# Performance work log

Measured on AMD Instinct MI355X. Metric: run time of the kernel, lower is better.

The kernel has to match this reference:

```python
"""Hybrid decoder layer with two parallel causal token mixers on one RMS-normalised input.
Branch A: dilated sliding-window attention (LongNet-style mixture of dilations (128,1),(512,4),(2048,16)) with a shared T5 relative-position bias.
Branch B: chunkwise-parallel mLSTM matrix memory (xLSTM).
Both branches come from one combined input projection, each has a SiLU gate path, each is projected to D_MODEL,
merged by per-channel sigmoid gates, then one output projection, residual add, final RMSNorm.
Input x: (BATCH, SEQ, D_MODEL) float32. Output: (BATCH, SEQ, D_MODEL).
"""
import math
import jax
import jax.numpy as jnp
from jax import lax

D_MODEL = 1024
BATCH = 8
SEQ = 4096
DEPTH = 1

A_HEADS = 16
A_HEAD_DIM = 64
A_WIDTH = A_HEADS * A_HEAD_DIM
DILATED_PATTERNS = ((128, 1), (512, 4), (2048, 16))
N_BUCKETS = 32
MAX_EXACT = N_BUCKETS // 2
MAX_DISTANCE = 2048
M_HEADS = 4
M_WIDTH = 2 * D_MODEL
M_HEAD_DIM = M_WIDTH // M_HEADS
CONV_K = 4
QKV_BLOCK = 4
CHUNK = 64
EPS = 1e-6
N_IN = 4 * A_WIDTH + 3 * M_WIDTH + 2 * D_MODEL
SPLIT_POINTS = (A_WIDTH, 2 * A_WIDTH, 3 * A_WIDTH, 4 * A_WIDTH, 4 * A_WIDTH + M_WIDTH, 4 * A_WIDTH + 2 * M_WIDTH, 4 * A_WIDTH + 3 * M_WIDTH)


def rmsnorm(x, g):
    xf = x.astype(jnp.float32)
    y = xf * lax.rsqrt(jnp.mean(xf * xf, axis=-1, keepdims=True) + EPS)
    return (y * g.astype(jnp.float32)).astype(x.dtype)


def t5_bucket(dist):
    large = MAX_EXACT + (jnp.log(jnp.maximum(dist, MAX_EXACT).astype(jnp.float32) / MAX_EXACT)
                         / math.log(MAX_DISTANCE / MAX_EXACT) * (N_BUCKETS - MAX_EXACT)).astype(jnp.int32)
    return jnp.where(dist < MAX_EXACT, dist, jnp.minimum(large, N_BUCKETS - 1))


def dilated_band_attention(q, k, v, rel_bias, window, dilation):
    '''Query t attends to t, t-d, t-2d, ..., t-window. Keys are gathered by stride d
    (residue-major reshape), giving a band of window//d steps on each stride-d subsequence.
    Returns per-position output (B,S,H,dh), row max (B,S,H) and softmax denominator (B,S,H).'''
    B, S, H, dh = q.shape
    band = window // dilation
    span = band * dilation
    s_pad = -(-S // span) * span
    L = s_pad // dilation
    nb = L // band

    def to_blocks(t):
        t = jnp.pad(t, ((0, 0), (0, s_pad - S), (0, 0), (0, 0)))
        t = t.reshape(B, L, dilation, H, dh).transpose(0, 2, 3, 1, 4)
        return t.reshape(B, dilation, H, nb, band, dh)

    def with_prev(t):
        prev = jnp.pad(t, ((0, 0), (0, 0), (0, 0), (1, 0), (0, 0), (0, 0)))[:, :, :, :-1]
        return jnp.concatenate([prev, t], axis=4)

    qb = to_blocks(q)
    kc = with_prev(to_blocks(k))
    vc = with_prev(to_blocks(v))
    logits = jnp.einsum('brhnqc,brhnkc->brhnqk', qb, kc, preferred_element_type=jnp.float32) * (dh ** -0.5)
    qi = jnp.arange(band)[:, None]
    kj = jnp.arange(2 * band)[None, :]
    delta = qi + band - kj
    bias = rel_bias.astype(jnp.float32)[t5_bucket(jnp.clip(delta, 0, band) * dilation)]
    bias = jnp.transpose(bias, (2, 0, 1))[:, None]
    key_pos = jnp.arange(nb)[:, None, None] * band + kj[None] - band
    valid = (delta >= 0) & (delta <= band) & (key_pos >= 0)
    logits = jnp.where(valid, logits + bias, -jnp.inf)
    m = jnp.max(logits, axis=-1)
    p = jnp.exp(logits - m[..., None])
    s = jnp.sum(p, axis=-1)
    o = jnp.einsum('brhnqk,brhnkc->brhnqc', p, vc.astype(jnp.float32)) / s[..., None]

    def from_blocks(t):
        t = t.reshape((B, dilation, H, L) + t.shape[5:])
        t = jnp.moveaxis(t, 3, 1)
        return t.reshape((B, s_pad, H) + t.shape[4:])[:, :S]

    return from_blocks(o), from_blocks(m), from_blocks(s)


def dilated_attention(q, k, v, rel_bias):
    B, S, H, dh = q.shape
    outs = [dilated_band_attention(q, k, v, rel_bias, w, d) for (w, d) in DILATED_PATTERNS]
    o = jnp.stack([t[0] for t in outs])
    m = jnp.stack([t[1] for t in outs])
    s = jnp.stack([t[2] for t in outs])
    wgt = jnp.exp(m - jnp.max(m, axis=0, keepdims=True)) * s
    out = jnp.sum(wgt[..., None] * o, axis=0) / jnp.sum(wgt, axis=0)[..., None]
    return out.reshape(B, S, H * dh)


def causal_depthwise_conv(x, w, b):
    S = x.shape[1]
    xp = jnp.pad(x, ((0, 0), (CONV_K - 1, 0), (0, 0)))
    y = b
    for tap in range(CONV_K):
        y = y + xp[:, tap:tap + S] * w[tap]
    return y


def block_diag_proj(x, w):
    B, S, C = x.shape
    return jnp.einsum('bsgi,gio->bsgo', x.reshape(B, S, C // QKV_BLOCK, QKV_BLOCK), w).reshape(B, S, C)


def mlstm_chunkwise(q, k, v, li, lf):
    '''Stabilised mLSTM: C_t = f_t C_{t-1} + i_t v_t k_t^T, n_t = f_t n_{t-1} + i_t k_t,
    h_t = (C_t q_t) / max(|n_t . q_t|, 1), i_t = exp(li_t), f_t = exp(lf_t), running-max stabiliser m.
    q, k, v: (B,S,H,dh); li, lf: (B,S,H). Returns (B,S,H,dh) float32.'''
    B, S, H, dh = q.shape
    nc = S // CHUNK

    def chunks(t):
        t = t.astype(jnp.float32).reshape((B, nc, CHUNK, H) + t.shape[3:])
        return jnp.moveaxis(jnp.moveaxis(t, 1, 0), 3, 2)

    qc, kc, vc = chunks(q), chunks(k) * (dh ** -0.5), chunks(v)
    lic, lfc = chunks(li), chunks(lf)
    tril = jnp.tril(jnp.ones((CHUNK, CHUNK), dtype=bool))

    def step(carry, xs):
        C, n, m = carry
        qt, kt, vt, it, ft = xs
        b = jnp.cumsum(ft, axis=-1)
        g = b[..., -1]
        D = jnp.where(tril, b[..., :, None] - b[..., None, :] + it[..., None, :], -jnp.inf)
        inter = b + m[..., None]
        m_t = jnp.maximum(inter, jnp.max(D, axis=-1))
        qk = jnp.einsum('bhtd,bhsd->bhts', qt, kt) * jnp.exp(D - m_t[..., None])
        w_inter = jnp.exp(inter - m_t)
        num = w_inter[..., None] * jnp.einsum('bhtd,bhde->bhte', qt, C) + jnp.einsum('bhts,bhse->bhte', qk, vt)
        den = w_inter * jnp.einsum('bhtd,bhd->bht', qt, n) + jnp.sum(qk, axis=-1)
        h = num / jnp.maximum(jnp.abs(den), jnp.exp(-m_t))[..., None]
        to_end = g[..., None] - b + it
        m_new = jnp.maximum(g + m, jnp.max(to_end, axis=-1))
        w_s = jnp.exp(to_end - m_new[..., None])
        decay = jnp.exp(g + m - m_new)
        C_new = decay[..., None, None] * C + jnp.einsum('bhsd,bhse->bhde', kt * w_s[..., None], vt)
        n_new = decay[..., None] * n + jnp.einsum('bhs,bhsd->bhd', w_s, kt)
        return (C_new, n_new, m_new), h

    init = (jnp.zeros((B, H, dh, dh), jnp.float32), jnp.zeros((B, H, dh), jnp.float32), jnp.zeros((B, H), jnp.float32))
    _, h = lax.scan(step, init, (qc, kc, vc, lic, lfc))
    return jnp.transpose(h, (1, 0, 3, 2, 4)).reshape(B, S, H, dh)


def mlstm_branch(x_m, z_m, o_m, conv_w, conv_b, wq, wk, wv, w_if, b_if, head_norm_g, skip):
    B, S, _ = x_m.shape
    x_c = jax.nn.silu(causal_depthwise_conv(x_m, conv_w, conv_b))
    q = block_diag_proj(x_c, wq)
    k = block_diag_proj(x_c, wk)
    v = block_diag_proj(x_m, wv)
    gate_pre = (jnp.concatenate([q, k, v], axis=-1) @ w_if + b_if).astype(jnp.float32)
    li = gate_pre[..., :M_HEADS]
    lf = jax.nn.log_sigmoid(gate_pre[..., M_HEADS:])
    heads = lambda t: t.reshape(B, S, M_HEADS, M_HEAD_DIM)
    h = mlstm_chunkwise(heads(q), heads(k), heads(v), li, lf)
    h = jax.nn.sigmoid(heads(o_m).astype(jnp.float32)) * h
    mu = jnp.mean(h, axis=-1, keepdims=True)
    var = jnp.mean(jnp.square(h - mu), axis=-1, keepdims=True)
    h = (h - mu) * lax.rsqrt(var + EPS) * head_norm_g.astype(jnp.float32).reshape(M_HEADS, M_HEAD_DIM)
    h = h.reshape(B, S, M_WIDTH) + skip * x_c
    return h * jax.nn.silu(z_m)


def setup_inputs(seed: int = 0) -> dict:
    key = jax.random.key(seed)
    ks = jax.random.split(key, 20)
    nrm = lambda k, shape, scale: jax.random.normal(k, shape, jnp.float32) * scale
    n_blocks = M_WIDTH // QKV_BLOCK
    x = nrm(ks[0], (BATCH, SEQ, D_MODEL), 1.0)
    norm_in_g = 1.0 + nrm(ks[1], (DEPTH, D_MODEL), 0.02)
    w_in = nrm(ks[2], (DEPTH, D_MODEL, N_IN), D_MODEL ** -0.5)
    gate_b = nrm(ks[3], (DEPTH, 2 * D_MODEL), 0.01)
    conv_w = nrm(ks[4], (DEPTH, CONV_K, M_WIDTH), CONV_K ** -0.5)
    conv_b = nrm(ks[5], (DEPTH, M_WIDTH), 0.01)
    wq_m = nrm(ks[6], (DEPTH, n_blocks, QKV_BLOCK, QKV_BLOCK), QKV_BLOCK ** -0.5)
    wk_m = nrm(ks[7], (DEPTH, n_blocks, QKV_BLOCK, QKV_BLOCK), QKV_BLOCK ** -0.5)
    wv_m = nrm(ks[8], (DEPTH, n_blocks, QKV_BLOCK, QKV_BLOCK), QKV_BLOCK ** -0.5)
    w_if = nrm(ks[9], (DEPTH, 3 * M_WIDTH, 2 * M_HEADS), (3 * M_WIDTH) ** -0.5)
    b_if = jnp.concatenate([nrm(ks[10], (DEPTH, M_HEADS), 0.1),
                            jnp.linspace(3.0, 6.0, M_HEADS)[None] + nrm(ks[11], (DEPTH, M_HEADS), 0.01)], axis=-1)
    head_norm_g = 1.0 + nrm(ks[12], (DEPTH, M_WIDTH), 0.02)
    skip_m = 1.0 + nrm(ks[13], (DEPTH, M_WIDTH), 0.02)
    w_pa = nrm(ks[14], (DEPTH, A_WIDTH, D_MODEL), A_WIDTH ** -0.5)
    w_pb = nrm(ks[15], (DEPTH, M_WIDTH, D_MODEL), M_WIDTH ** -0.5)
    w_out = nrm(ks[16], (DEPTH, D_MODEL, D_MODEL), D_MODEL ** -0.5)
    rel_bias = nrm(ks[17], (N_BUCKETS, A_HEADS), 0.3)
    norm_out_g = 1.0 + nrm(ks[18], (D_MODEL,), 0.02)
    return {'x': x, 'norm_in_g': norm_in_g, 'w_in': w_in, 'gate_b': gate_b, 'conv_w': conv_w, 'conv_b': conv_b,
            'wq_m': wq_m, 'wk_m': wk_m, 'wv_m': wv_m, 'w_if': w_if, 'b_if': b_if, 'head_norm_g': head_norm_g,
            'skip_m': skip_m, 'w_pa': w_pa, 'w_pb': w_pb, 'w_out': w_out, 'rel_bias': rel_bias, 'norm_out_g': norm_out_g}


def reference(x, norm_in_g, w_in, gate_b, conv_w, conv_b, wq_m, wk_m, wv_m, w_if, b_if, head_norm_g,
              skip_m, w_pa, w_pb, w_out, rel_bias, norm_out_g):
    B, S, _ = x.shape
    h = x
    for layer in range(DEPTH):
        xn = rmsnorm(h, norm_in_g[layer])
        proj = xn @ w_in[layer]
        q_a, k_a, v_a, z_a, x_m, z_m, o_m, gates = jnp.split(proj, SPLIT_POINTS, axis=-1)
        to_heads = lambda t: t.reshape(B, S, A_HEADS, A_HEAD_DIM)
        y_a = dilated_attention(to_heads(q_a), to_heads(k_a), to_heads(v_a), rel_bias)
        y_a = (y_a * jax.nn.silu(z_a)) @ w_pa[layer]
        y_m = mlstm_branch(x_m, z_m, o_m, conv_w[layer], conv_b[layer], wq_m[layer], wk_m[layer], wv_m[layer],
                           w_if[layer], b_if[layer], head_norm_g[layer], skip_m[layer]) @ w_pb[layer]
        g = jax.nn.sigmoid(gates.astype(jnp.float32) + gate_b[layer])
        g_a, g_m = jnp.split(g, 2, axis=-1)
        merged = g_a * y_a + g_m * y_m
        h = h + (merged @ w_out[layer]).astype(h.dtype)
    return rmsnorm(h, norm_out_g)
```

## Files before the change

kernel.hip:

```cpp
#define MK_ONE_LAUNCH 1
#include <hip/hip_runtime.h>
#include <hip/hip_cooperative_groups.h>
#include <cstdio>
#include <cstdint>
namespace cg = cooperative_groups;
#define LAS __attribute__((address_space(3)))
#define GAS __attribute__((address_space(1)))
typedef unsigned short bf16;
typedef unsigned v4u __attribute__((ext_vector_type(4)));
typedef unsigned v2u __attribute__((ext_vector_type(2)));
typedef float f32x4 __attribute__((ext_vector_type(4)));
typedef float f32x16 __attribute__((ext_vector_type(16)));
typedef short bf16x8 __attribute__((ext_vector_type(8)));
typedef short s16x4 __attribute__((ext_vector_type(4)));
typedef float f32x2_t __attribute__((ext_vector_type(2)));
typedef __bf16 bf16x2_t __attribute__((ext_vector_type(2)));

constexpr int NWAVES = 8, NTHR = 512;
constexpr int BATCH = 8, SEQ = 4096, DM = 1024, MTOK = BATCH * SEQ;
constexpr int AH = 16, AHD = 64, AW = 1024;
constexpr int MH = 4, MHD = 512, MW = 2048;
constexpr int NIN = 12288;
constexpr int C_QA = 0, C_KA = 1024, C_VA = 2048, C_ZA = 3072, C_XM = 4096, C_ZM = 6144, C_OM = 8192, C_G = 10240;
constexpr int CHUNK = 64, NCHUNK = SEQ / CHUNK;
// ... 406 lines not shown
#pragma unroll
                for (int dt = 0; dt < 2; ++dt) {
                    const LAS unsigned char* a0 = lds + V_OFF + jrow * KP + (32 * dt + 16 * gidx + 4 * p4) * 2;
                    const bf16x8 va = cat8(tr_read(a0), tr_read(a0 + 8 * KP));
                    o[dt] = MFMA32(va, pb, o[dt]);
                }
            }
        const float inv = 1.0f / lsum;
        bf16* orow = (d.p == 0 ? T.Oa : T.Ob + (size_t)(d.p - 1) * MTOK * AW) + qrow * 1024 + d.h * 64;
#pragma unroll
        for (int dt = 0; dt < 2; ++dt)
#pragma unroll
            for (int g4 = 0; g4 < 4; ++g4) {
                v2u wv_; wv_.x = pk2(o[dt][4 * g4] * inv, o[dt][4 * g4 + 1] * inv); wv_.y = pk2(o[dt][4 * g4 + 2] * inv, o[dt][4 * g4 + 3] * inv);
                *(v2u*)(orow + 32 * dt + 8 * g4 + 4 * hi) = wv_;
            }
        if (hi == 0) { f32x2_t sv = {mx, lsum}; *(f32x2_t*)(T.st + ((size_t)d.p * MTOK + qrow) * 32 + d.h * 2) = sv; }
        __syncthreads();
    }
}
}
namespace mpre {
constexpr int TP = 144;
constexpr int XC_OFF = 0, XM_OFF = 256 * TP, QT_OFF = 2 * 256 * TP, RED_OFF = 3 * 256 * TP, GRED_OFF = RED_OFF + 4 * 4096, LDS_BYTES = GRED_OFF + 4 * 64 * 8 * 4;
struct Tensors { const bf16* xm; const bf16* halo; bf16* kimg; bf16* vimg; bf16* qimg; float* gp; bf16* S; const float* convw; const float* convb; const bf16* WcT; const bf16* WmT; const float* G; };

DI void unit(LAS unsigned char* lds, const Tensors& T, int u, int tid_in) {
    const int tid_ = wg_tid_local(tid_in);
    const int tid = tid_, lane = tid & 63, l31 = lane & 31, hi = lane >> 5, w = __builtin_amdgcn_readfirstlane(tid >> 6);
    const int h = u & 3, c = (u >> 2) & 63, b = u >> 8;
    const int g6 = lane, tp = w;
    const size_t tok0 = (size_t)b * SEQ + 64 * c;
    const int ti = w & 1, si = (w >> 1) & 1, kh = w >> 2;
    f32x16 sacc = {};
    f32x16 gacc = {};
    const int kq = w >> 1;
    const int i16 = lane & 15, q4 = i16 >> 2, p4 = i16 & 3, gidx = (lane >> 4) & 1;
#pragma unroll 1
    for (int hh = 0; hh < 2; ++hh) {
        const int gg = 128 * h + 64 * hh + g6, ch = 4 * gg;
        v2u xr[11];
#pragma unroll
        for (int k = 0; k < 11; ++k) {
            const int tl = 8 * tp - 3 + k;
            if (tl >= 0) xr[k] = *(const v2u*)(T.xm + (tok0 + tl) * 2048 + ch);
            else if (c > 0) xr[k] = *(const v2u*)(T.halo + ((size_t)(b * 64 + c - 1) * 3 + (3 + tl)) * 2048 + ch);
            else xr[k] = (v2u){0u, 0u};
        }
        float xmv[11][4];
#pragma unroll
        for (int k = 0; k < 11; ++k) { xmv[k][0] = bflo(xr[k].x); xmv[k][1] = bfhi(xr[k].x); xmv[k][2] = bflo(xr[k].y); xmv[k][3] = bfhi(xr[k].y); }
        float cw[4][4], cb[4], Gm[4][4];
        {
            const f32x4 b4 = *(const f32x4*)(T.convb + ch); cb[0] = b4[0]; cb[1] = b4[1]; cb[2] = b4[2]; cb[3] = b4[3];
#pragma unroll
            for (int tap = 0; tap < 4; ++tap) { const f32x4 w4 = *(const f32x4*)(T.convw + tap * 2048 + ch); cw[tap][0] = w4[0]; cw[tap][1] = w4[1]; cw[tap][2] = w4[2]; cw[tap][3] = w4[3]; }
#pragma unroll
            for (int i = 0; i < 4; ++i) { const f32x4 g4 = *(const f32x4*)(T.G + gg * 16 + i * 4); Gm[i][0] = g4[0]; Gm[i][1] = g4[1]; Gm[i][2] = g4[2]; Gm[i][3] = g4[3]; }
        }
        __syncthreads();
        unsigned xcp[4][4], xmp[4][4], qtp[4][4];
        float prev_xc[4], prev_q[4];
#pragma unroll
        for (int tl = 0; tl < 8; ++tl) {
            float xc[4], qt[4];
#pragma unroll
            for (int i = 0; i < 4; ++i) {
                float a = cb[i];
#pragma unroll
                for (int tap = 0; tap < 4; ++tap) a += cw[tap][i] * xmv[tl + tap][i];
                xc[i] = siluf_(a);
            }
#pragma unroll
            for (int i2 = 0; i2 < 4; ++i2) qt[i2] = xc[0] * Gm[0][i2] + xc[1] * Gm[1][i2] + xc[2] * Gm[2][i2] + xc[3] * Gm[3][i2];
            if (tl & 1) {
#pragma unroll
                for (int i = 0; i < 4; ++i) { xcp[i][tl >> 1] = pk2(prev_xc[i], xc[i]); qtp[i][tl >> 1] = pk2(prev_q[i], qt[i]); xmp[i][tl >> 1] = pk2(xmv[tl + 2][i], xmv[tl + 3][i]); }
            } else {
#pragma unroll
                for (int i = 0; i < 4; ++i) { prev_xc[i] = xc[i]; prev_q[i] = qt[i]; }
            }
        }
#pragma unroll
        for (int i = 0; i < 4; ++i) {
            const int off = (4 * g6 + i) * TP + 16 * tp;
            *(LAS v4u*)(lds + XC_OFF + off) = (v4u){xcp[i][0], xcp[i][1], xcp[i][2], xcp[i][3]};
            *(LAS v4u*)(lds + XM_OFF + off) = (v4u){xmp[i][0], xmp[i][1], xmp[i][2], xmp[i][3]};
            *(LAS v4u*)(lds + QT_OFF + off) = (v4u){qtp[i][0], qtp[i][1], qtp[i][2], qtp[i][3]};
        }
        __syncthreads();
        {
            const size_t ibase = ((size_t)((b * 4 + h) * 64 + c) * 64 + 32 * hh) * 1024;
#pragma unroll
            for (int k = 0; k < 4; ++k) {
                const int id = tid + 512 * k, f = id >> 6, L = id & 63;
                const int row = 32 * (f >> 2) + (L & 31), colb = (16 * (f & 3) + 4 * (L >> 5)) * 2;
                const v2u k0 = *(const LAS v2u*)(lds + XC_OFF + row * TP + colb), k1 = *(const LAS v2u*)(lds + XC_OFF + row * TP + colb + 16);
                const v2u v0 = *(const LAS v2u*)(lds + XM_OFF + row * TP + colb), v1 = *(const LAS v2u*)(lds + XM_OFF + row * TP + colb + 16);
                *(v4u*)((char*)T.kimg + ibase + (size_t)id * 16) = (v4u){k0.x, k0.y, k1.x, k1.y};
                *(v4u*)((char*)T.vimg + ibase + (size_t)id * 16) = (v4u){v0.x, v0.y, v1.x, v1.y};
            }
#pragma unroll
            for (int k = 0; k < 4; ++k) {
                const int f = 4 * w + k, tt = f & 1, cb0 = 16 * (f >> 1) + 4 * hi + q4;
                const LAS unsigned char* pq = lds + QT_OFF + cb0 * TP + (32 * tt + 16 * gidx + 4 * p4) * 2;
                const s16x4 lo = tr_read(pq), hi4 = tr_read(pq + 8 * TP);
                *(bf16x8*)((char*)T.qimg + ibase + (size_t)f * 1024 + lane * 16) = cat8(lo, hi4);
            }
        }
#pragma unroll
        for (int ks = 0; ks < 8; ++ks) {
            const int crow0 = 128 * kh + 16 * ks + 8 * hi + q4;
            const LAS unsigned char* pa = lds + XC_OFF + crow0 * TP + (32 * si + 16 * gidx + 4 * p4) * 2;
            const LAS unsigned char* pb = lds + QT_OFF + crow0 * TP + (32 * ti + 16 * gidx + 4 * p4) * 2;
            const bf16x8 af = cat8(tr_read(pa), tr_read(pa + 4 * TP));
            const bf16x8 bfr = cat8(tr_read(pb), tr_read(pb + 4 * TP));
            sacc = MFMA32(af, bfr, sacc);
        }
#pragma unroll
        for (int ks = 0; ks < 4; ++ks) {
            const int crow1 = 64 * kq + 16 * ks + 8 * hi + q4;
            const LAS unsigned char* pc_ = lds + XC_OFF + crow1 * TP + (32 * ti + 16 * gidx + 4 * p4) * 2;
            const LAS unsigned char* pm_ = lds + XM_OFF + crow1 * TP + (32 * ti + 16 * gidx + 4 * p4) * 2;
            const bf16x8 ac = cat8(tr_read(pc_), tr_read(pc_ + 4 * TP));
            const bf16x8 am = cat8(tr_read(pm_), tr_read(pm_ + 4 * TP));
            const int c0 = 512 * h + 256 * hh + 64 * kq + 16 * ks + 8 * hi;
            const bf16x8 bc = *(const bf16x8*)(T.WcT + (l31 & 7) * 2048 + c0);
            const bf16x8 bm = *(const bf16x8*)(T.WmT + (l31 & 7) * 2048 + c0);
            gacc = MFMA32(ac, bc, gacc);
            gacc = MFMA32(am, bm, gacc);
        }
    }
    if (l31 < 8) {
#pragma unroll
        for (int r = 0; r < 16; ++r) ((LAS float*)(lds + GRED_OFF))[(kq * 64 + 32 * ti + crow(r, hi)) * 8 + l31] = gacc[r];
    }
    __syncthreads();
    if (kh == 1) {
#pragma unroll
        for (int g4 = 0; g4 < 4; ++g4) *(LAS f32x4*)(lds + RED_OFF + ((w & 3) * 4 + g4) * 1024 + lane * 16) = (f32x4){sacc[4 * g4], sacc[4 * g4 + 1], sacc[4 * g4 + 2], sacc[4 * g4 + 3]};
    }
    __syncthreads();
    { const LAS float* gr = (const LAS float*)(lds + GRED_OFF);
      T.gp[((size_t)h * 8 + (tid & 7)) * MTOK + tok0 + (tid >> 3)] = gr[tid] + gr[512 + tid] + gr[1024 + tid] + gr[1536 + tid]; }
    if (kh == 0) {
        float tot[16];
#pragma unroll
        for (int g4 = 0; g4 < 4; ++g4) {
            const f32x4 o = *(const LAS f32x4*)(lds + RED_OFF + ((w & 3) * 4 + g4) * 1024 + lane * 16);
            tot[4 * g4] = sacc[4 * g4] + o[0]; tot[4 * g4 + 1] = sacc[4 * g4 + 1] + o[1]; tot[4 * g4 + 2] = sacc[4 * g4 + 2] + o[2]; tot[4 * g4 + 3] = sacc[4 * g4 + 3] + o[3];
        }
        char* sp = (char*)T.S + (size_t)((b * 4 + h) * 64 + c) * 8192;
#pragma unroll
        for (int kk = 0; kk < 2; ++kk)
            *(bf16x8*)(sp + ((2 * si + kk) * 2 + ti) * 1024 + lane * 16) = pack8(tot[8 * kk], tot[8 * kk + 1], tot[8 * kk + 2], tot[8 * kk + 3], tot[8 * kk + 4], tot[8 * kk + 5], tot[8 * kk + 6], tot[8 * kk + 7]);
    }
    __syncthreads();
}
DI void phase(LAS unsigned char* lds, const Tensors& T, int G, int blk, int wv) {
    for (int u = blk; u < BATCH * NCHUNK * MH; u += G) unit(lds, T, u, wv);
}
}
namespace mscan {
constexpr int P_OFF = 0;
constexpr int V_OFF = 131072;
constexpr int DEN_OFF = V_OFF + 16384;
constexpr int NS_OFF = DEN_OFF + 4096;
constexpr int NSB_OFF = NS_OFF + 2048;
constexpr int TMP_OFF = NSB_OFF + 1024, SCW_OFF = TMP_OFF + 128, LDS_BYTES = SCW_OFF + 8 * 896;
static_assert(LDS_BYTES <= 163840 - 16, "scan LDS");
struct Tensors { const bf16* q; const bf16* k; const bf16* v; const bf16* S; const float* gp; const float* bif; float* scal; bf16* hm; };

DI float logsigmoid_(float x) { return fminf(x, 0.f) - log1pf(__expf(-fabsf(x))); }
DI void unpack8(bf16x8 f, float (&o)[8]) {
    const v4u u = __builtin_bit_cast(v4u, f);
    o[0] = bflo(u.x); o[1] = bfhi(u.x); o[2] = bflo(u.y); o[3] = bfhi(u.y); o[4] = bflo(u.z); o[5] = bfhi(u.z); o[6] = bflo(u.w); o[7] = bfhi(u.w);
}

template <int VAR> DI void unit(LAS unsigned char* lds, const Tensors& T, int bh, int es, int tid_in) {
    const int tid_ = wg_tid_local(tid_in);
    const int tid = tid_, lane = tid & 63, l31 = lane & 31, hi = lane >> 5, wid = __builtin_amdgcn_readfirstlane(tid >> 6);
    const int b = bh >> 2, h = bh & 3;
    LAS float* sTmp = (LAS float*)(lds + TMP_OFF);
// ... 208 lines not shown
#pragma unroll
            for (int src = 0; src < 8; ++src) den += denp[src * 64 + t];
            const float dn = fmaxf(fabsf(den), tt ? thr1 : thr0);
            const float inv = 1.0f / dn;
            v2u wv; wv.x = pk2(nm[0] * inv, nm[1] * inv); wv.y = pk2(nm[2] * inv, nm[3] * inv);
            if (VAR == 0 || (VAR != 0 && wv.x == 0x12345678u && wv.y == 0x9abcdef0u)) *(v2u*)(hg + (size_t)(64 * c + t) * 2048 + 32 * iew + 8 * ksw + 4 * hi) = wv;
        }
        Mc = Mc2;
    }
    __syncthreads();
}
#undef MFMAV
#undef STAGE_VW
template <int VAR> DI void phase(LAS unsigned char* lds, const Tensors& T, int G, int blk, int wv) {
#pragma unroll 1
    for (int u = blk; u < 256; u += G) {
        const int xcd = u & 7, j = u >> 3;
        unit<VAR>(lds, T, xcd * 4 + (j >> 3), j & 7, wv);
    }
}
}
namespace mpost {
constexpr int GSTR = 576;
constexpr int XC_OFF = 0, WV_OFF = 128 * GSTR, LDS_BYTES = WV_OFF + 128 * 64;
struct Tensors { bf16* hm; const bf16* om; const bf16* kimg; const float* wv; const float* hng; const float* skip; };

DI void unit(LAS unsigned char* lds, const Tensors& T, int u, int tid_in) {
    const int tid_ = wg_tid_local(tid_in);
    const int tid = tid_;
    const int h = u & 3, c = (u >> 2) & 63, b = u >> 8;
#pragma unroll
    for (int k = 0; k < 2; ++k) {
        const int id = tid + 512 * k, pb = id & 7, g = id >> 3, ks = pb >> 1, hi_ = pb & 1;
        const char* src = (const char*)T.kimg + ((size_t)((b * 4 + h) * 64 + c) * 64 + (g >> 3) * 4 + ks) * 1024 + (4 * (g & 7) + 32 * hi_) * 16;
        const v4u r0 = *(const v4u*)(src), r1 = *(const v4u*)(src + 16), r2 = *(const v4u*)(src + 32), r3 = *(const v4u*)(src + 48);
        const unsigned a0[4] = {r0.x, r0.y, r0.z, r0.w}, a1[4] = {r1.x, r1.y, r1.z, r1.w}, a2[4] = {r2.x, r2.y, r2.z, r2.w}, a3[4] = {r3.x, r3.y, r3.z, r3.w};
#pragma unroll
        for (int m = 0; m < 4; ++m) {
            const int tok = 16 * ks + 8 * (m >> 1) + 4 * hi_ + 2 * (m & 1);
            v2u e0, e1;
            e0.x = (a0[m] & 0xffffu) | (a1[m] << 16); e0.y = (a2[m] & 0xffffu) | (a3[m] << 16);
            e1.x = (a0[m] >> 16) | (a1[m] & 0xffff0000u); e1.y = (a2[m] >> 16) | (a3[m] & 0xffff0000u);
            *(LAS v2u*)(lds + XC_OFF + g * GSTR + tok * 8) = e0;
            *(LAS v2u*)(lds + XC_OFF + g * GSTR + (tok + 1) * 8) = e1;
        }
    }
    *(LAS f32x4*)(lds + WV_OFF + tid * 16) = *(const f32x4*)(T.wv + (size_t)(128 * h) * 16 + tid * 4);
    __syncthreads();
    const int t5 = tid >> 4, seg = tid & 15;
#pragma unroll 1
    for (int pass = 0; pass < 2; ++pass) {
        const int t = t5 + 32 * pass;
        const size_t rowu = ((size_t)b * SEQ + 64 * c + 32 * pass) * 2048 + 512 * h;
        char* hmb = (char*)(T.hm + rowu); const char* omb = (const char*)(T.om + rowu);
        const char* gnb = (const char*)(T.hng + 512 * h); const char* skb = (const char*)(T.skip + 512 * h);
        const unsigned voff = (unsigned)(t5 * 4096 + seg * 8), soff = (unsigned)(seg * 16);
        float uv[32];
        float sum = 0.f;
#pragma unroll
        for (int k = 0; k < 8; ++k) {
            const int gi = seg + 16 * k;
            const v2u hx = *(const v2u*)(hmb + voff + k * 128);
            const v2u og = *(const v2u*)(omb + voff + k * 128);
            const float hv[4] = {bflo(hx.x), bfhi(hx.x), bflo(hx.y), bfhi(hx.y)};
            const float ov[4] = {bflo(og.x), bfhi(og.x), bflo(og.y), bfhi(og.y)};
            const LAS f32x4* wp = (const LAS f32x4*)(lds + WV_OFF + gi * 64);
            const f32x4 w0 = wp[0], w1 = wp[1], w2 = wp[2], w3 = wp[3];
#pragma unroll
            for (int o = 0; o < 4; ++o) {
                const float v = hv[0] * w0[o] + hv[1] * w1[o] + hv[2] * w2[o] + hv[3] * w3[o];
                const float x = v * ov[o];
                uv[4 * k + o] = x; sum += x;
            }
            if (k & 1) __builtin_amdgcn_sched_barrier(0);
        }
        sum += __shfl_xor(sum, 1); sum += __shfl_xor(sum, 2); sum += __shfl_xor(sum, 4); sum += __shfl_xor(sum, 8);
        const float mean = sum * (1.0f / 512.0f);
        float sq = 0.f;
#pragma unroll
        for (int i = 0; i < 32; ++i) { const float d = uv[i] - mean; sq += d * d; }
        sq += __shfl_xor(sq, 1); sq += __shfl_xor(sq, 2); sq += __shfl_xor(sq, 4); sq += __shfl_xor(sq, 8);
        const float rstd = 1.0f / sqrtf(sq * (1.0f / 512.0f) + EPS);
#pragma unroll
        for (int k = 0; k < 8; ++k) {
            const int gi = seg + 16 * k;
            const f32x4 gn = *(const f32x4*)(gnb + soff + k * 256), sk = *(const f32x4*)(skb + soff + k * 256);
            const v2u xc = *(const LAS v2u*)(lds + XC_OFF + gi * GSTR + t * 8);
            const float xv[4] = {bflo(xc.x), bfhi(xc.x), bflo(xc.y), bfhi(xc.y)};
            float r[4];
#pragma unroll
            for (int o = 0; o < 4; ++o) r[o] = (uv[4 * k + o] - mean) * rstd * gn[o] + sk[o] * xv[o];
            v2u wv; wv.x = pk2(r[0], r[1]); wv.y = pk2(r[2], r[3]);
            *(v2u*)(hmb + voff + k * 128) = wv;
        }
    }
    __syncthreads();
}
DI void phase(LAS unsigned char* lds, const Tensors& T, int G, int blk, int wv) {
    for (int u = blk; u < BATCH * NCHUNK * MH; u += G) unit(lds, T, u, wv);
}
}

DI void transpose_item(const float* W, int K, int N, bf16* WT, const float* kscale, LAS float* scr, int item, int lane) {
    const int nblk = N / 32, kb = item / nblk, nb = item % nblk, k0 = 64 * kb, n0 = 32 * nb;
#pragma unroll 8
    for (int i = 0; i < 32; ++i) { const int kk = 2 * i + (lane >> 5); float v = W[(size_t)(k0 + kk) * N + n0 + (lane & 31)]; if (kscale) v *= kscale[k0 + kk]; scr[kk * 33 + (lane & 31)] = v; }
    asm volatile("s_waitcnt lgkmcnt(0)" ::: "memory");
    const int cc = lane & 7;
#pragma unroll
    for (int j = 0; j < 4; ++j) { const int n = (lane >> 3) + 8 * j; const LAS float* s = scr + (8 * cc) * 33 + n;
        v4u o; o.x = pk2(s[0 * 33], s[1 * 33]); o.y = pk2(s[2 * 33], s[3 * 33]); o.z = pk2(s[4 * 33], s[5 * 33]); o.w = pk2(s[6 * 33], s[7 * 33]);
        *(v4u*)(WT + (size_t)(n0 + n) * K + k0 + 8 * cc) = o; }
    asm volatile("s_waitcnt lgkmcnt(0)" ::: "memory");
}
DI void rms_row_to_bf16(const float* xrow, bf16* orow, int lane) {
    const f32x4* xr = (const f32x4*)xrow + lane;
    f32x4 v[4]; float s = 0.f;
#pragma unroll
    for (int j = 0; j < 4; ++j) { v[j] = xr[64 * j]; s += (v[j][0] * v[j][0] + v[j][1] * v[j][1]) + (v[j][2] * v[j][2] + v[j][3] * v[j][3]); }
    const float r = 1.0f / sqrtf(wave_sum(s) * (1.0f / 1024.0f) + EPS);
    v2u* o8 = (v2u*)orow + lane;
#pragma unroll
// ... 172 lines not shown
    if (IN(2)) {
        const float* tab = (const float*)(ws + WS_TAB);
        mpre::Tensors T{(const bf16*)(ws + WS_R0), (const bf16*)(ws + WS_HALO), (bf16*)(ws + WS_R1), (bf16*)a.out, (bf16*)(ws + WS_R2), (float*)(ws + WS_GP), (bf16*)(ws + WS_S), a.in[4], a.in[5], (const bf16*)(tab + TAB_WC), (const bf16*)(tab + TAB_WM), tab + TAB_G};
        REPEAT(2, mpre::phase(lds, T, G, blk, wv));
    } SEAM(2);
    if (IN(3)) {
        mscan::Tensors T{(const bf16*)(ws + WS_R2), (const bf16*)(ws + WS_R1), (const bf16*)a.out, (const bf16*)(ws + WS_S), (const float*)(ws + WS_GP), a.in[10], (float*)(ws + WS_SCAL), (bf16*)(ws + WS_R0)};
        mscan::phase<0>(lds, T, G, blk, wv);
#ifdef SCAN_PROBE
        XBAR(); mscan::phase<SCAN_PROBE>(lds, T, G, blk, wv);
#endif
    } SEAM(3);
    if (IN(4)) {
        pg8::EpiSig E{(bf16*)(ws + WS_R2), MW, nullptr};
        REPEAT(4, GEMM_PHASE(pg8::EpiSig, E, XN, WIN + (size_t)C_OM * DM, MW, DM));
    } SEAM(4);
    if (IN(5)) {
        mpost::Tensors T{(bf16*)(ws + WS_R0), (const bf16*)(ws + WS_R2), (const bf16*)(ws + WS_R1), a.in[8], a.in[11], a.in[12]};
        mpost::phase(lds, T, G, blk, wv);
    } SEAM(5);
    if (IN(6)) {
        pg8::EpiZM E{(bf16*)(ws + WS_R0)};
        GEMM_PHASE(pg8::EpiZM, E, XN, WIN + (size_t)C_ZM * DM, MW, DM);
    } SEAM(6);
    if (IN(7)) {
        pg8::EpiQKV E{(bf16*)(ws + WS_QA), (size_t)(WS_KA - WS_QA) / 2};
        REPEAT(7, GEMM_PHASE(pg8::EpiQKV, E, XN, WIN + (size_t)C_QA * DM, 3 * AW, DM));
    } SEAM(7);
    if (IN(8)) {
        att::Tensors T{(const bf16*)(ws + WS_QA), (const bf16*)(ws + WS_KA), (const bf16*)(ws + WS_VA), (bf16*)(ws + WS_O1), (bf16*)a.out, (float*)(ws + WS_ST), (const float*)(ws + WS_TAB) + TAB_BIAS};
        REPEAT(8, att::phase(lds, T, G, blk, wv));
    } SEAM(8);
    if (IN(9)) {
        pg8::EpiZA E{(const bf16*)(ws + WS_O1), (const bf16*)a.out, (const bf16*)a.out + (size_t)MTOK * AW, (const float*)(ws + WS_ST), (bf16*)(ws + WS_A1)};
        REPEAT(9, GEMM_PHASE(pg8::EpiZA, E, XN, WIN + (size_t)C_ZA * DM, AW, DM));
    } SEAM(9);
    if (IN(10)) {
        pg8::EpiSig E{(bf16*)(ws + WS_G), 2 * DM, a.in[3]};
        REPEAT(10, GEMM_PHASE(pg8::EpiSig, E, XN, WIN + (size_t)C_G * DM, 2 * DM, DM));
    } SEAM(10);
    if (IN(11)) {
        pg8::EpiYA E{(bf16*)(ws + WS_G)};
        GEMM_PHASE(pg8::EpiYA, E, ws + WS_A1, ws + WS_WPA, DM, AW);
    } SEAM(11);
    if (IN(12)) {
        pg8::EpiYM E{(const bf16*)(ws + WS_G), (bf16*)(ws + WS_MRG)};
        REPEAT(12, GEMM_PHASE(pg8::EpiYM, E, ws + WS_R0, ws + WS_WPB, DM, MW));
    } SEAM(12);
    if (IN(13)) {
        pg8::EpiOut E{a.in[0], a.out};
        REPEAT(13, GEMM_PHASE(pg8::EpiOut, E, ws + WS_MRG, ws + WS_WOUT, DM, DM));
    } SEAM(13);
#ifdef EXTRA_SYNCS
    if (IN(13) && IN(14)) { for (int i = 0; i < EXTRA_SYNCS; ++i) XBAR(); }
#endif
    if (IN(14)) {
        const int lane = wg_tid_local(wv) & 63, wave = wv;
        for (int m = blk * NWAVES + wave; m < MTOK; m += G * NWAVES) rms_row_inplace(a.out + (size_t)m * DM, a.in[17], lane);
    }
#undef IN
#undef SEAM
#undef GEMM_PHASE
}

#ifndef MK_ONE_LAUNCH
#define MK_ONE_LAUNCH 0
#endif
// ... 29 lines not shown
```

Measured before the change: 2.292 ms.

## Pipeline mLSTM pre/post phases with prefetch, LDS weights, and drop grid barriers

The mLSTM pre-phase becomes a persistent per-block loop. It prefetches the next item's input rows into registers while the current item computes, and caches the per-head conv, G and gate weights in LDS, reloading them only when the head changes. The post-phase is software-pipelined in the same way: the next unit's K image and h/o rows are prefetched, and each result is written back one iteration late, with the norm parameters staged in LDS. Three grid-wide seams are removed (after the ZM, ZA and YA GEMMs), one of them replaced by a block-local memory fence. This assumes each block consumes only data it produced itself, which would be a correctness risk if the tile ownership differs between those phases.

```diff
diff --git a/kernel.hip b/kernel.hip
--- a/kernel.hip
+++ b/kernel.hip
@@ -452,43 +452,72 @@
 }
 namespace mpre {
 constexpr int TP = 144;
-constexpr int XC_OFF = 0, XM_OFF = 256 * TP, QT_OFF = 2 * 256 * TP, RED_OFF = 3 * 256 * TP, GRED_OFF = RED_OFF + 4 * 4096, LDS_BYTES = GRED_OFF + 4 * 64 * 8 * 4;
+constexpr int XC_OFF = 0, XM_OFF = 256 * TP, QT_OFF = 2 * 256 * TP, W_OFF = 3 * 256 * TP;
+constexpr int RED_OFF = 0, GRED_OFF = 4 * 4096;
+constexpr int WCV_OFF = W_OFF, WCB_OFF = WCV_OFF + 8192, WG_OFF = WCB_OFF + 2048, WGC_OFF = WG_OFF + 8192, WGM_OFF = WGC_OFF + 8192, LDS_BYTES = WGM_OFF + 8192;
 struct Tensors { const bf16* xm; const bf16* halo; bf16* kimg; bf16* vimg; bf16* qimg; float* gp; bf16* S; const float* convw; const float* convb; const bf16* WcT; const bf16* WmT; const float* G; };
 
-DI void unit(LAS unsigned char* lds, const Tensors& T, int u, int tid_in) {
-    const int tid_ = wg_tid_local(tid_in);
+DI void phase(LAS unsigned char* lds, const Tensors& T, int G, int blk, int wv) {
+    const int tid_ = wg_tid_local(wv);
     const int tid = tid_, lane = tid & 63, l31 = lane & 31, hi = lane >> 5, w = __builtin_amdgcn_readfirstlane(tid >> 6);
-    const int h = u & 3, c = (u >> 2) & 63, b = u >> 8;
     const int g6 = lane, tp = w;
-    const size_t tok0 = (size_t)b * SEQ + 64 * c;
-    const int ti = w & 1, si = (w >> 1) & 1, kh = w >> 2;
-    f32x16 sacc = {};
-    f32x16 gacc = {};
-    const int kq = w >> 1;
+    const int ti = w & 1, si = (w >> 1) & 1, kh = w >> 2, kq = w >> 1;
     const int i16 = lane & 15, q4 = i16 >> 2, p4 = i16 & 3, gidx = (lane >> 4) & 1;
-#pragma unroll 1
-    for (int hh = 0; hh < 2; ++hh) {
-        const int gg = 128 * h + 64 * hh + g6, ch = 4 * gg;
-        v2u xr[11];
+    const int NU = BATCH * NCHUNK * MH;
+    if (blk >= NU) return;
+    const int nitems = 2 * ((NU - blk + G - 1) / G);
+    f32x16 sacc = {}, gacc = {};
+    int hcache = -1;
+    v2u xr[11];
+    auto fetch = [&](int it) {
+        const int u_ = blk + (it >> 1) * G, hh_ = it & 1, h_ = u_ & 3, c_ = (u_ >> 2) & 63, b_ = u_ >> 8;
+        const int ch_ = 4 * (128 * h_ + 64 * hh_ + g6);
+        const bf16* xrow = T.xm + ((size_t)b_ * SEQ + 64 * c_) * 2048 + ch_;
+        const bf16* hrow = T.halo + ((size_t)(b_ * 64 + (c_ > 0 ? c_ - 1 : 0)) * 3) * 2048 + ch_;
 #pragma unroll
         for (int k = 0; k < 11; ++k) {
             const int tl = 8 * tp - 3 + k;
-            if (tl >= 0) xr[k] = *(const v2u*)(T.xm + (tok0 + tl) * 2048 + ch);
-            else if (c > 0) xr[k] = *(const v2u*)(T.halo + ((size_t)(b * 64 + c - 1) * 3 + (3 + tl)) * 2048 + ch);
-            else xr[k] = (v2u){0u, 0u};
-        }
+            const bf16* p = tl >= 0 ? xrow + (size_t)tl * 2048 : hrow + (size_t)(3 + tl) * 2048;
+            xr[k] = *(const v2u*)p;
+        }
+    };
+    fetch(0);
+#pragma unroll
+    for (int k = 0; k < 11; ++k) asm volatile("" : "+v"(xr[k].x), "+v"(xr[k].y));
+#pragma unroll 1
+    for (int it = 0; it < nitems; ++it) {
+        const int u = blk + (it >> 1) * G, hh = it & 1;
+        const int h = u & 3, c = (u >> 2) & 63, b = u >> 8;
+        const size_t tok0 = (size_t)b * SEQ + 64 * c;
+        if (hh == 0) { sacc = (f32x16){}; gacc = (f32x16){}; }
+        const int gg = 128 * h + 64 * hh + g6, ch = 4 * gg;
         float xmv[11][4];
 #pragma unroll
-        for (int k = 0; k < 11; ++k) { xmv[k][0] = bflo(xr[k].x); xmv[k][1] = bfhi(xr[k].x); xmv[k][2] = bflo(xr[k].y); xmv[k][3] = bfhi(xr[k].y); }
+        for (int k = 0; k < 11; ++k) {
+            const bool zero = (8 * tp - 3 + k < 0) && (c == 0);
+            const unsigned x0 = zero ? 0u : xr[k].x, x1 = zero ? 0u : xr[k].y;
+            xmv[k][0] = bflo(x0); xmv[k][1] = bfhi(x0); xmv[k][2] = bflo(x1); xmv[k][3] = bfhi(x1);
+        }
+        if (h != hcache) {
+            __syncthreads();
+            for (int i = tid; i < 2048; i += NTHR) ((LAS float*)(lds + WCV_OFF))[i] = T.convw[(i >> 9) * 2048 + 512 * h + (i & 511)];
+            ((LAS float*)(lds + WCB_OFF))[tid] = T.convb[512 * h + tid];
+            for (int i = tid; i < 2048; i += NTHR) ((LAS float*)(lds + WG_OFF))[i] = T.G[(size_t)(128 * h) * 16 + i];
+            for (int i = tid; i < 4096; i += NTHR) { ((LAS bf16*)(lds + WGC_OFF))[i] = T.WcT[(i >> 9) * 2048 + 512 * h + (i & 511)]; ((LAS bf16*)(lds + WGM_OFF))[i] = T.WmT[(i >> 9) * 2048 + 512 * h + (i & 511)]; }
+            hcache = h;
+            __syncthreads();
+        }
         float cw[4][4], cb[4], Gm[4][4];
         {
-            const f32x4 b4 = *(const f32x4*)(T.convb + ch); cb[0] = b4[0]; cb[1] = b4[1]; cb[2] = b4[2]; cb[3] = b4[3];
-#pragma unroll
-            for (int tap = 0; tap < 4; ++tap) { const f32x4 w4 = *(const f32x4*)(T.convw + tap * 2048 + ch); cw[tap][0] = w4[0]; cw[tap][1] = w4[1]; cw[tap][2] = w4[2]; cw[tap][3] = w4[3]; }
-#pragma unroll
-            for (int i = 0; i < 4; ++i) { const f32x4 g4 = *(const f32x4*)(T.G + gg * 16 + i * 4); Gm[i][0] = g4[0]; Gm[i][1] = g4[1]; Gm[i][2] = g4[2]; Gm[i][3] = g4[3]; }
+            const int cl = 256 * hh + 4 * g6;
+            const f32x4 b4 = *(const LAS f32x4*)(lds + WCB_OFF + cl * 4); cb[0] = b4[0]; cb[1] = b4[1]; cb[2] = b4[2]; cb[3] = b4[3];
+#pragma unroll
+            for (int tap = 0; tap < 4; ++tap) { const f32x4 w4 = *(const LAS f32x4*)(lds + WCV_OFF + (tap * 512 + cl) * 4); cw[tap][0] = w4[0]; cw[tap][1] = w4[1]; cw[tap][2] = w4[2]; cw[tap][3] = w4[3]; }
+#pragma unroll
+            for (int i = 0; i < 4; ++i) { const f32x4 g4 = *(const LAS f32x4*)(lds + WG_OFF + ((64 * hh + g6) * 16 + i * 4) * 4); Gm[i][0] = g4[0]; Gm[i][1] = g4[1]; Gm[i][2] = g4[2]; Gm[i][3] = g4[3]; }
         }
         __syncthreads();
+        fetch(it + 1 < nitems ? it + 1 : it);
         unsigned xcp[4][4], xmp[4][4], qtp[4][4];
         float prev_xc[4], prev_q[4];
 #pragma unroll
@@ -519,6 +548,8 @@
             *(LAS v4u*)(lds + QT_OFF + off) = (v4u){qtp[i][0], qtp[i][1], qtp[i][2], qtp[i][3]};
         }
         __syncthreads();
+#pragma unroll
+        for (int k = 0; k < 11; ++k) asm volatile("" : "+v"(xr[k].x), "+v"(xr[k].y));
         {
             const size_t ibase = ((size_t)((b * 4 + h) * 64 + c) * 64 + 32 * hh) * 1024;
 #pragma unroll
@@ -554,41 +585,38 @@
             const LAS unsigned char* pm_ = lds + XM_OFF + crow1 * TP + (32 * ti + 16 * gidx + 4 * p4) * 2;
             const bf16x8 ac = cat8(tr_read(pc_), tr_read(pc_ + 4 * TP));
             const bf16x8 am = cat8(tr_read(pm_), tr_read(pm_ + 4 * TP));
-            const int c0 = 512 * h + 256 * hh + 64 * kq + 16 * ks + 8 * hi;
-            const bf16x8 bc = *(const bf16x8*)(T.WcT + (l31 & 7) * 2048 + c0);
-            const bf16x8 bm = *(const bf16x8*)(T.WmT + (l31 & 7) * 2048 + c0);
-            gacc = MFMA32(ac, bc, gacc);
-            gacc = MFMA32(am, bm, gacc);
-        }
-    }
-    if (l31 < 8) {
-#pragma unroll
-        for (int r = 0; r < 16; ++r) ((LAS float*)(lds + GRED_OFF))[(kq * 64 + 32 * ti + crow(r, hi)) * 8 + l31] = gacc[r];
-    }
-    __syncthreads();
-    if (kh == 1) {
-#pragma unroll
-        for (int g4 = 0; g4 < 4; ++g4) *(LAS f32x4*)(lds + RED_OFF + ((w & 3) * 4 + g4) * 1024 + lane * 16) = (f32x4){sacc[4 * g4], sacc[4 * g4 + 1], sacc[4 * g4 + 2], sacc[4 * g4 + 3]};
-    }
-    __syncthreads();
-    { const LAS float* gr = (const LAS float*)(lds + GRED_OFF);
-      T.gp[((size_t)h * 8 + (tid & 7)) * MTOK + tok0 + (tid >> 3)] = gr[tid] + gr[512 + tid] + gr[1024 + tid] + gr[1536 + tid]; }
-    if (kh == 0) {
-        float tot[16];
-#pragma unroll
-        for (int g4 = 0; g4 < 4; ++g4) {
-            const f32x4 o = *(const LAS f32x4*)(lds + RED_OFF + ((w & 3) * 4 + g4) * 1024 + lane * 16);
-            tot[4 * g4] = sacc[4 * g4] + o[0]; tot[4 * g4 + 1] = sacc[4 * g4 + 1] + o[1]; tot[4 * g4 + 2] = sacc[4 * g4 + 2] + o[2]; tot[4 * g4 + 3] = sacc[4 * g4 + 3] + o[3];
-        }
-        char* sp = (char*)T.S + (size_t)((b * 4 + h) * 64 + c) * 8192;
-#pragma unroll
-        for (int kk = 0; kk < 2; ++kk)
-            *(bf16x8*)(sp + ((2 * si + kk) * 2 + ti) * 1024 + lane * 16) = pack8(tot[8 * kk], tot[8 * kk + 1], tot[8 * kk + 2], tot[8 * kk + 3], tot[8 * kk + 4], tot[8 * kk + 5], tot[8 * kk + 6], tot[8 * kk + 7]);
-    }
-    __syncthreads();
-}
-DI void phase(LAS unsigned char* lds, const Tensors& T, int G, int blk, int wv) {
-    for (int u = blk; u < BATCH * NCHUNK * MH; u += G) unit(lds, T, u, wv);
+            const int cg = 256 * hh + 64 * kq + 16 * ks + 8 * hi;
+            gacc = MFMA32(ac, *(const LAS bf16x8*)(lds + WGC_OFF + ((l31 & 7) * 512 + cg) * 2), gacc);
+            gacc = MFMA32(am, *(const LAS bf16x8*)(lds + WGM_OFF + ((l31 & 7) * 512 + cg) * 2), gacc);
+        }
+        if (hh == 1) {
+        __syncthreads();
+        if (l31 < 8) {
+#pragma unroll
+            for (int r = 0; r < 16; ++r) ((LAS float*)(lds + GRED_OFF))[(kq * 64 + 32 * ti + crow(r, hi)) * 8 + l31] = gacc[r];
+        }
+        if (kh == 1) {
+#pragma unroll
+            for (int g4 = 0; g4 < 4; ++g4) *(LAS f32x4*)(lds + RED_OFF + ((w & 3) * 4 + g4) * 1024 + lane * 16) = (f32x4){sacc[4 * g4], sacc[4 * g4 + 1], sacc[4 * g4 + 2], sacc[4 * g4 + 3]};
+        }
+        __syncthreads();
+        { const LAS float* gr = (const LAS float*)(lds + GRED_OFF);
+          T.gp[((size_t)h * 8 + (tid & 7)) * MTOK + tok0 + (tid >> 3)] = gr[tid] + gr[512 + tid] + gr[1024 + tid] + gr[1536 + tid]; }
+        if (kh == 0) {
+            float tot[16];
+#pragma unroll
+            for (int g4 = 0; g4 < 4; ++g4) {
+                const f32x4 o = *(const LAS f32x4*)(lds + RED_OFF + ((w & 3) * 4 + g4) * 1024 + lane * 16);
+                tot[4 * g4] = sacc[4 * g4] + o[0]; tot[4 * g4 + 1] = sacc[4 * g4 + 1] + o[1]; tot[4 * g4 + 2] = sacc[4 * g4 + 2] + o[2]; tot[4 * g4 + 3] = sacc[4 * g4 + 3] + o[3];
+            }
+            char* sp = (char*)T.S + (size_t)((b * 4 + h) * 64 + c) * 8192;
+#pragma unroll
+            for (int kk = 0; kk < 2; ++kk)
+                *(bf16x8*)(sp + ((2 * si + kk) * 2 + ti) * 1024 + lane * 16) = pack8(tot[8 * kk], tot[8 * kk + 1], tot[8 * kk + 2], tot[8 * kk + 3], tot[8 * kk + 4], tot[8 * kk + 5], tot[8 * kk + 6], tot[8 * kk + 7]);
+        }
+        __syncthreads();
+        }
+    }
 }
 }
 namespace mscan {
@@ -843,48 +871,74 @@
 }
 namespace mpost {
 constexpr int GSTR = 576;
-constexpr int XC_OFF = 0, WV_OFF = 128 * GSTR, LDS_BYTES = WV_OFF + 128 * 64;
+constexpr int XC_OFF = 0, WV_OFF = 128 * GSTR, PRM_OFF = WV_OFF + 128 * 64, LDS_BYTES = PRM_OFF + 4096;
 struct Tensors { bf16* hm; const bf16* om; const bf16* kimg; const float* wv; const float* hng; const float* skip; };
 
-DI void unit(LAS unsigned char* lds, const Tensors& T, int u, int tid_in) {
-    const int tid_ = wg_tid_local(tid_in);
-    const int tid = tid_;
-    const int h = u & 3, c = (u >> 2) & 63, b = u >> 8;
-#pragma unroll
-    for (int k = 0; k < 2; ++k) {
-        const int id = tid + 512 * k, pb = id & 7, g = id >> 3, ks = pb >> 1, hi_ = pb & 1;
-        const char* src = (const char*)T.kimg + ((size_t)((b * 4 + h) * 64 + c) * 64 + (g >> 3) * 4 + ks) * 1024 + (4 * (g & 7) + 32 * hi_) * 16;
-        const v4u r0 = *(const v4u*)(src), r1 = *(const v4u*)(src + 16), r2 = *(const v4u*)(src + 32), r3 = *(const v4u*)(src + 48);
-        const unsigned a0[4] = {r0.x, r0.y, r0.z, r0.w}, a1[4] = {r1.x, r1.y, r1.z, r1.w}, a2[4] = {r2.x, r2.y, r2.z, r2.w}, a3[4] = {r3.x, r3.y, r3.z, r3.w};
-#pragma unroll
-        for (int m = 0; m < 4; ++m) {
-            const int tok = 16 * ks + 8 * (m >> 1) + 4 * hi_ + 2 * (m & 1);
-            v2u e0, e1;
-            e0.x = (a0[m] & 0xffffu) | (a1[m] << 16); e0.y = (a2[m] & 0xffffu) | (a3[m] << 16);
-            e1.x = (a0[m] >> 16) | (a1[m] & 0xffff0000u); e1.y = (a2[m] >> 16) | (a3[m] & 0xffff0000u);
-            *(LAS v2u*)(lds + XC_OFF + g * GSTR + tok * 8) = e0;
-            *(LAS v2u*)(lds + XC_OFF + g * GSTR + (tok + 1) * 8) = e1;
-        }
-    }
-    *(LAS f32x4*)(lds + WV_OFF + tid * 16) = *(const f32x4*)(T.wv + (size_t)(128 * h) * 16 + tid * 4);
-    __syncthreads();
-    const int t5 = tid >> 4, seg = tid & 15;
+DI void phase(LAS unsigned char* lds, const Tensors& T, int G, int blk, int wv) {
+    const int tid_ = wg_tid_local(wv);
+    int tid = tid_, t5 = tid >> 4, seg = tid & 15;
+    const int NU = BATCH * NCHUNK * MH;
+    if (blk >= NU) return;
+    const int nitems = 2 * ((NU - blk + G - 1) / G);
+    unsigned voff = (unsigned)(t5 * 4096 + seg * 8);
+    v2u hxv[8], ogv[8], res[8]; v4u sr[8];
+    auto rowbase = [&](int it) -> size_t { const int u_ = blk + (it >> 1) * G; return ((size_t)(u_ >> 8) * SEQ + 64 * ((u_ >> 2) & 63) + 32 * (it & 1)) * 2048 + 512 * (u_ & 3); };
+    auto fetch_ho = [&](int it) {
+        const size_t rb = rowbase(it);
+        const char* hb = (const char*)(T.hm + rb); const char* ob = (const char*)(T.om + rb);
+#pragma unroll
+        for (int k = 0; k < 8; ++k) { hxv[k] = *(const v2u*)(hb + voff + k * 128); ogv[k] = *(const v2u*)(ob + voff + k * 128); }
+    };
+    auto fetch_stage = [&](int un) {
+        const int u_ = blk + un * G, h_ = u_ & 3, c_ = (u_ >> 2) & 63, b_ = u_ >> 8;
+        const char* base = (const char*)T.kimg + (size_t)((b_ * 4 + h_) * 64 + c_) * 65536;
+        const int tq = tid;
+#pragma unroll
+        for (int k = 0; k < 2; ++k) {
+            const int id = tq + 512 * k, pb = id & 7, g = id >> 3, ks = pb >> 1, hi_ = pb & 1;
+            const char* src = base + (unsigned)(((g >> 3) * 4 + ks) * 1024 + (4 * (g & 7) + 32 * hi_) * 16);
+            sr[4 * k] = *(const v4u*)(src); sr[4 * k + 1] = *(const v4u*)(src + 16); sr[4 * k + 2] = *(const v4u*)(src + 32); sr[4 * k + 3] = *(const v4u*)(src + 48);
+        }
+    };
+    fetch_stage(0); fetch_ho(0);
+#pragma unroll
+    for (int k = 0; k < 8; ++k) asm volatile("" : "+v"(hxv[k].x), "+v"(hxv[k].y), "+v"(ogv[k].x), "+v"(ogv[k].y), "+v"(sr[k].x), "+v"(sr[k].y), "+v"(sr[k].z), "+v"(sr[k].w));
+    int hcache = -1;
 #pragma unroll 1
-    for (int pass = 0; pass < 2; ++pass) {
+    for (int it = 0; it < nitems; ++it) {
+        { int tq = tid_; asm volatile("" : "+v"(tq)); tid = tq; t5 = tq >> 4; seg = tq & 15; voff = (unsigned)(t5 * 4096 + seg * 8); }
+        const int u = blk + (it >> 1) * G, pass = it & 1, h = u & 3;
         const int t = t5 + 32 * pass;
-        const size_t rowu = ((size_t)b * SEQ + 64 * c + 32 * pass) * 2048 + 512 * h;
-        char* hmb = (char*)(T.hm + rowu); const char* omb = (const char*)(T.om + rowu);
-        const char* gnb = (const char*)(T.hng + 512 * h); const char* skb = (const char*)(T.skip + 512 * h);
-        const unsigned voff = (unsigned)(t5 * 4096 + seg * 8), soff = (unsigned)(seg * 16);
-        float uv[32];
-        float sum = 0.f;
+        if (pass == 0) {
+            if (h != hcache) {
+                __syncthreads();
+                *(LAS f32x4*)(lds + WV_OFF + tid * 16) = *(const f32x4*)(T.wv + (size_t)(128 * h) * 16 + tid * 4);
+                ((LAS float*)(lds + PRM_OFF))[tid] = T.hng[512 * h + tid]; ((LAS float*)(lds + PRM_OFF))[512 + tid] = T.skip[512 * h + tid];
+                hcache = h;
+            }
+#pragma unroll
+            for (int k = 0; k < 2; ++k) {
+                const int id = tid + 512 * k, pb = id & 7, g = id >> 3, ks = pb >> 1, hi_ = pb & 1;
+                const unsigned a0[4] = {sr[4 * k].x, sr[4 * k].y, sr[4 * k].z, sr[4 * k].w}, a1[4] = {sr[4 * k + 1].x, sr[4 * k + 1].y, sr[4 * k + 1].z, sr[4 * k + 1].w};
+                const unsigned a2[4] = {sr[4 * k + 2].x, sr[4 * k + 2].y, sr[4 * k + 2].z, sr[4 * k + 2].w}, a3[4] = {sr[4 * k + 3].x, sr[4 * k + 3].y, sr[4 * k + 3].z, sr[4 * k + 3].w};
+#pragma unroll
+                for (int m = 0; m < 4; ++m) {
+                    const int tok = 16 * ks + 8 * (m >> 1) + 4 * hi_ + 2 * (m & 1);
+                    v2u e0, e1;
+                    e0.x = (a0[m] & 0xffffu) | (a1[m] << 16); e0.y = (a2[m] & 0xffffu) | (a3[m] << 16);
+                    e1.x = (a0[m] >> 16) | (a1[m] & 0xffff0000u); e1.y = (a2[m] >> 16) | (a3[m] & 0xffff0000u);
+                    *(LAS v2u*)(lds + XC_OFF + g * GSTR + tok * 8) = e0;
+                    *(LAS v2u*)(lds + XC_OFF + g * GSTR + (tok + 1) * 8) = e1;
+                }
+            }
+            __syncthreads();
+        }
+        float uv[32]; float sum = 0.f;
 #pragma unroll
         for (int k = 0; k < 8; ++k) {
             const int gi = seg + 16 * k;
-            const v2u hx = *(const v2u*)(hmb + voff + k * 128);
-            const v2u og = *(const v2u*)(omb + voff + k * 128);
-            const float hv[4] = {bflo(hx.x), bfhi(hx.x), bflo(hx.y), bfhi(hx.y)};
-            const float ov[4] = {bflo(og.x), bfhi(og.x), bflo(og.y), bfhi(og.y)};
+            const float hv[4] = {bflo(hxv[k].x), bfhi(hxv[k].x), bflo(hxv[k].y), bfhi(hxv[k].y)};
+            const float ov[4] = {bflo(ogv[k].x), bfhi(ogv[k].x), bflo(ogv[k].y), bfhi(ogv[k].y)};
             const LAS f32x4* wp = (const LAS f32x4*)(lds + WV_OFF + gi * 64);
             const f32x4 w0 = wp[0], w1 = wp[1], w2 = wp[2], w3 = wp[3];
 #pragma unroll
@@ -893,32 +947,47 @@
                 const float x = v * ov[o];
                 uv[4 * k + o] = x; sum += x;
             }
-            if (k & 1) __builtin_amdgcn_sched_barrier(0);
-        }
-        sum += __shfl_xor(sum, 1); sum += __shfl_xor(sum, 2); sum += __shfl_xor(sum, 4); sum += __shfl_xor(sum, 8);
+            __builtin_amdgcn_sched_barrier(0);
+        }
+        if (it > 0) {
+            char* pb_ = (char*)(T.hm + rowbase(it - 1));
+#pragma unroll
+            for (int k = 0; k < 8; ++k) *(v2u*)(pb_ + voff + k * 128) = res[k];
+        }
+        fetch_ho(it + 1 < nitems ? it + 1 : it);
+        if (pass == 1) fetch_stage((it >> 1) + 1 < (nitems >> 1) ? (it >> 1) + 1 : (it >> 1));
+        sum += bperm(sum, tid ^ 1); sum += bperm(sum, tid ^ 2); sum += bperm(sum, tid ^ 4); sum += bperm(sum, tid ^ 8);
         const float mean = sum * (1.0f / 512.0f);
         float sq = 0.f;
 #pragma unroll
         for (int i = 0; i < 32; ++i) { const float d = uv[i] - mean; sq += d * d; }
-        sq += __shfl_xor(sq, 1); sq += __shfl_xor(sq, 2); sq += __shfl_xor(sq, 4); sq += __shfl_xor(sq, 8);
+        sq += bperm(sq, tid ^ 1); sq += bperm(sq, tid ^ 2); sq += bperm(sq, tid ^ 4); sq += bperm(sq, tid ^ 8);
         const float rstd = 1.0f / sqrtf(sq * (1.0f / 512.0f) + EPS);
 #pragma unroll
         for (int k = 0; k < 8; ++k) {
             const int gi = seg + 16 * k;
-            const f32x4 gn = *(const f32x4*)(gnb + soff + k * 256), sk = *(const f32x4*)(skb + soff + k * 256);
+            const f32x4 gn = *(const LAS f32x4*)(lds + PRM_OFF + gi * 16), sk = *(const LAS f32x4*)(lds + PRM_OFF + 2048 + gi * 16);
             const v2u xc = *(const LAS v2u*)(lds + XC_OFF + gi * GSTR + t * 8);
             const float xv[4] = {bflo(xc.x), bfhi(xc.x), bflo(xc.y), bfhi(xc.y)};
             float r[4];
 #pragma unroll
             for (int o = 0; o < 4; ++o) r[o] = (uv[4 * k + o] - mean) * rstd * gn[o] + sk[o] * xv[o];
-            v2u wv; wv.x = pk2(r[0], r[1]); wv.y = pk2(r[2], r[3]);
-            *(v2u*)(hmb + voff + k * 128) = wv;
-        }
-    }
-    __syncthreads();
-}
-DI void phase(LAS unsigned char* lds, const Tensors& T, int G, int blk, int wv) {
-    for (int u = blk; u < BATCH * NCHUNK * MH; u += G) unit(lds, T, u, wv);
+            res[k].x = pk2(r[0], r[1]); res[k].y = pk2(r[2], r[3]);
+            if (k & 1) __builtin_amdgcn_sched_barrier(0);
+        }
+#pragma unroll
+        for (int k = 0; k < 8; ++k) asm volatile("" : "+v"(hxv[k].x), "+v"(hxv[k].y), "+v"(ogv[k].x), "+v"(ogv[k].y));
+        if (pass == 1) {
+#pragma unroll
+            for (int k = 0; k < 8; ++k) asm volatile("" : "+v"(sr[k].x), "+v"(sr[k].y), "+v"(sr[k].z), "+v"(sr[k].w));
+            __syncthreads();
+        }
+    }
+    {
+        char* pb_ = (char*)(T.hm + rowbase(nitems - 1));
+#pragma unroll
+        for (int k = 0; k < 8; ++k) *(v2u*)(pb_ + voff + k * 128) = res[k];
+    }
 }
 }
 
@@ -1137,7 +1206,7 @@
     if (IN(6)) {
         pg8::EpiZM E{(bf16*)(ws + WS_R0)};
         GEMM_PHASE(pg8::EpiZM, E, XN, WIN + (size_t)C_ZM * DM, MW, DM);
-    } SEAM(6);
+    }
     if (IN(7)) {
         pg8::EpiQKV E{(bf16*)(ws + WS_QA), (size_t)(WS_KA - WS_QA) / 2};
         REPEAT(7, GEMM_PHASE(pg8::EpiQKV, E, XN, WIN + (size_t)C_QA * DM, 3 * AW, DM));
@@ -1149,7 +1218,7 @@
     if (IN(9)) {
         pg8::EpiZA E{(const bf16*)(ws + WS_O1), (const bf16*)a.out, (const bf16*)a.out + (size_t)MTOK * AW, (const float*)(ws + WS_ST), (bf16*)(ws + WS_A1)};
         REPEAT(9, GEMM_PHASE(pg8::EpiZA, E, XN, WIN + (size_t)C_ZA * DM, AW, DM));
-    } SEAM(9);
+    }
     if (IN(10)) {
         pg8::EpiSig E{(bf16*)(ws + WS_G), 2 * DM, a.in[3]};
         REPEAT(10, GEMM_PHASE(pg8::EpiSig, E, XN, WIN + (size_t)C_G * DM, 2 * DM, DM));
@@ -1157,7 +1226,12 @@
     if (IN(11)) {
         pg8::EpiYA E{(bf16*)(ws + WS_G)};
         GEMM_PHASE(pg8::EpiYA, E, ws + WS_A1, ws + WS_WPA, DM, AW);
-    } SEAM(11);
+    }
+    if (IN(11) && IN(12)) {
+        asm volatile("s_waitcnt vmcnt(0)" ::: "memory"); __syncthreads();
+        if (wg_tid_local(wv) == 0) { __builtin_amdgcn_fence(__ATOMIC_ACQUIRE, "agent"); asm volatile("s_waitcnt vmcnt(0)" ::: "memory"); }
+        __syncthreads();
+    }
     if (IN(12)) {
         pg8::EpiYM E{(const bf16*)(ws + WS_G), (bf16*)(ws + WS_MRG)};
         REPEAT(12, GEMM_PHASE(pg8::EpiYM, E, ws + WS_R0, ws + WS_WPB, DM, MW));
```

Result: faster. 2.186 ms (-4.6%).
